# Performance work log

Hardware: AMD Instinct MI355X
Metric: run time of the kernel (lower is better)

The kernel has to match this reference:

```python
"""Hybrid interleaved decoder trunk: 2 layers, causal over all SEQ positions.

Layer i uses token mixer (i mod 2): 0 -> multi-head latent attention (DeepSeek-V3 style,
low-rank compressed q / kv, decoupled shared rotary key), 1 -> forgetting attention
(FoX style, data-dependent cumulative log-forget-gate logit bias, no positional encoding).
Each layer: macaron half-step SwiGLU -> token mixer -> macaron half-step SwiGLU ->
gated per-layer input embedding (Gemma-3n style). Pre-RMSNorm before every sub-layer,
per-head RMS QK-norm in both attention mixers.

Inputs:  x (BATCH, SEQ, D_MODEL) f32, p (DEPTH, BATCH, SEQ, 256) f32,
         positions (BATCH, SEQ) int32, plus stacked per-layer parameters.
Output:  (BATCH, SEQ, D_MODEL) residual stream after DEPTH layers.
"""
import jax, jax.numpy as jnp
from jax import lax

D_MODEL = 1024
BATCH = 2
SEQ = 16384
DEPTH = 2

PLE_DIM = 256
N_MIXERS = 2
D_FF = 2816
FFN_HALF = 0.5
MLA_HEADS = 16
MLA_Q_RANK = 512
MLA_KV_RANK = 256
MLA_NOPE = 64
MLA_ROPE = 32
MLA_V = 64
ROPE_THETA = 10000.0
FOX_HEADS = 16
FOX_HEAD_DIM = 64
Q_BLOCK = 128
EPS = 1e-6
N_MLA_LAYERS = (DEPTH + N_MIXERS - 1) // N_MIXERS
N_FOX_LAYERS = DEPTH // N_MIXERS


def rms_norm(x, g):
    xf = x.astype(jnp.float32)
    y = xf * lax.rsqrt(jnp.mean(xf * xf, axis=-1, keepdims=True) + EPS)
    return (y * g.astype(jnp.float32)).astype(x.dtype)


def swiglu(x, w_in, w_out):
    gate, up = jnp.split(x @ w_in, 2, axis=-1)
    return (jax.nn.silu(gate) * up) @ w_out


def rope(x, pos):
    r = x.shape[-1]
    inv_freq = ROPE_THETA ** (-jnp.arange(0, r, 2, dtype=jnp.float32) / r)
    ang = pos.astype(jnp.float32)[:, :, None, None] * inv_freq
    cos = jnp.cos(ang).astype(x.dtype)
    sin = jnp.sin(ang).astype(x.dtype)
    x1, x2 = jnp.split(x, 2, axis=-1)
    return jnp.concatenate([x1 * cos - x2 * sin, x1 * sin + x2 * cos], axis=-1)


def block_causal_attention(q, k, v, decay=None):
    """Causal softmax attention swept in Q_BLOCK-query blocks.
    q, k: (B, S, H, dk); v: (B, S, H, dv); decay: (B, S, H) inclusive cumsum of
    log forget gates or None. logit[t, s] += decay[t] - decay[s] (sum over s<j<=t)."""
    b, s, h, dk = q.shape
    dv = v.shape[-1]
    nb = s // Q_BLOCK
    scale = dk ** -0.5
    qb = q.reshape(b, nb, Q_BLOCK, h, dk).transpose(1, 0, 2, 3, 4)
    blk = jnp.arange(nb)
    k_pos = jnp.arange(s)
    c_k = None if decay is None else decay.transpose(0, 2, 1)

    def attend(qi, i, c_qi):
        logits = jnp.einsum('bqhd,bkhd->bhqk', qi, k).astype(jnp.float32) * scale
        if c_qi is not None:
            logits = logits + c_qi[:, :, :, None] - c_k[:, :, None, :]
        q_pos = i * Q_BLOCK + jnp.arange(Q_BLOCK)
        mask = k_pos[None, :] <= q_pos[:, None]
        logits = jnp.where(mask[None, None], logits, -jnp.inf)
        probs = jax.nn.softmax(logits, axis=-1)
        return jnp.einsum('bhqk,bkhd->bqhd', probs.astype(v.dtype), v)

    if decay is None:
        out = lax.map(lambda a: attend(a[0], a[1], None), (qb, blk))
    else:
        c_qb = decay.reshape(b, nb, Q_BLOCK, h).transpose(1, 0, 3, 2)
        out = lax.map(lambda a: attend(a[0], a[1], a[2]), (qb, blk, c_qb))
    return out.transpose(1, 0, 2, 3, 4).reshape(b, s, h, dv)


def mla_mixer(hn, pos, w_in, g_q_lat, w_uq, g_kv_lat, w_ukv, g_qn, g_kn, w_o):
    b, s, _ = hn.shape
    z = hn @ w_in
    c_q = z[..., :MLA_Q_RANK]
    c_kv = z[..., MLA_Q_RANK:MLA_Q_RANK + MLA_KV_RANK]
    k_pe = z[..., MLA_Q_RANK + MLA_KV_RANK:]
    q = (rms_norm(c_q, g_q_lat) @ w_uq).reshape(b, s, MLA_HEADS, MLA_NOPE + MLA_ROPE)
    kv = (rms_norm(c_kv, g_kv_lat) @ w_ukv).reshape(b, s, MLA_HEADS, MLA_NOPE + MLA_V)
    k_nope, v = kv[..., :MLA_NOPE], kv[..., MLA_NOPE:]
    k_pe_h = jnp.broadcast_to(k_pe[:, :, None, :], (b, s, MLA_HEADS, MLA_ROPE))
    k = jnp.concatenate([k_nope, k_pe_h], axis=-1)
    q = rms_norm(q, g_qn)
    k = rms_norm(k, g_kn)
    q = jnp.concatenate([q[..., :MLA_NOPE], rope(q[..., MLA_NOPE:], pos)], axis=-1)
    k = jnp.concatenate([k[..., :MLA_NOPE], rope(k[..., MLA_NOPE:], pos)], axis=-1)
    o = block_causal_attention(q, k, v)
    return o.reshape(b, s, MLA_HEADS * MLA_V) @ w_o


def fox_mixer(hn, w_in, b_f, g_qn, g_kn, w_o):
    b, s, _ = hn.shape
    hd = FOX_HEADS * FOX_HEAD_DIM
    z = hn @ w_in
    q = z[..., :hd].reshape(b, s, FOX_HEADS, FOX_HEAD_DIM)
    k = z[..., hd:2 * hd].reshape(b, s, FOX_HEADS, FOX_HEAD_DIM)
    v = z[..., 2 * hd:3 * hd].reshape(b, s, FOX_HEADS, FOX_HEAD_DIM)
    f_logit = z[..., 3 * hd:].astype(jnp.float32) + b_f.astype(jnp.float32)
    log_f = jax.nn.log_sigmoid(f_logit)
    decay = jnp.cumsum(log_f, axis=1)
    q = rms_norm(q, g_qn)
    k = rms_norm(k, g_kn)
    o = block_causal_attention(q, k, v, decay)
    return o.reshape(b, s, hd) @ w_o


def setup_inputs(seed: int = 0) -> dict:
    key = jax.random.key(seed)
    ks = iter(jax.random.split(key, 40))

    def dense(shape, fan_in):
        return jax.random.normal(next(ks), shape, jnp.float32) * (fan_in ** -0.5)

    def gain(shape):
        return 1.0 + 0.1 * jax.random.normal(next(ks), shape, jnp.float32)

    x = jax.random.normal(next(ks), (BATCH, SEQ, D_MODEL), jnp.float32)
    p = jax.random.normal(next(ks), (DEPTH, BATCH, SEQ, PLE_DIM), jnp.float32)
    positions = jnp.broadcast_to(jnp.arange(SEQ, dtype=jnp.int32), (BATCH, SEQ))
    na, nf = N_MLA_LAYERS, N_FOX_LAYERS
    fox_in = 3 * FOX_HEADS * FOX_HEAD_DIM + FOX_HEADS
    return {
        "x": x,
        "p": p,
        "positions": positions,
        "g_ffn1": gain((DEPTH, D_MODEL)),
        "g_mix": gain((DEPTH, D_MODEL)),
        "g_ffn2": gain((DEPTH, D_MODEL)),
        "g_ple": gain((DEPTH, D_MODEL)),
        "ffn1_w_in": dense((DEPTH, D_MODEL, 2 * D_FF), D_MODEL),
        "ffn1_w_out": dense((DEPTH, D_FF, D_MODEL), D_FF),
        "ffn2_w_in": dense((DEPTH, D_MODEL, 2 * D_FF), D_MODEL),
        "ffn2_w_out": dense((DEPTH, D_FF, D_MODEL), D_FF),
        "ple_w_proj": dense((DEPTH, PLE_DIM, D_MODEL), PLE_DIM),
        "ple_w_gate": dense((DEPTH, D_MODEL, D_MODEL), D_MODEL),
        "mla_w_in": dense((na, D_MODEL, MLA_Q_RANK + MLA_KV_RANK + MLA_ROPE), D_MODEL),
        "mla_g_q_lat": gain((na, MLA_Q_RANK)),
        "mla_w_uq": dense((na, MLA_Q_RANK, MLA_HEADS * (MLA_NOPE + MLA_ROPE)), MLA_Q_RANK),
        "mla_g_kv_lat": gain((na, MLA_KV_RANK)),
        "mla_w_ukv": dense((na, MLA_KV_RANK, MLA_HEADS * (MLA_NOPE + MLA_V)), MLA_KV_RANK),
        "mla_g_qn": gain((na, MLA_NOPE + MLA_ROPE)),
        "mla_g_kn": gain((na, MLA_NOPE + MLA_ROPE)),
        "mla_w_o": dense((na, MLA_HEADS * MLA_V, D_MODEL), MLA_HEADS * MLA_V),
        "fox_w_in": dense((nf, D_MODEL, fox_in), D_MODEL),
        "fox_b_f": jax.random.uniform(next(ks), (nf, FOX_HEADS), jnp.float32, 1.0, 4.0),
        "fox_g_qn": gain((nf, FOX_HEAD_DIM)),
        "fox_g_kn": gain((nf, FOX_HEAD_DIM)),
        "fox_w_o": dense((nf, FOX_HEADS * FOX_HEAD_DIM, D_MODEL), FOX_HEADS * FOX_HEAD_DIM),
    }


def reference(x, p, positions, g_ffn1, g_mix, g_ffn2, g_ple,
              ffn1_w_in, ffn1_w_out, ffn2_w_in, ffn2_w_out, ple_w_proj, ple_w_gate,
              mla_w_in, mla_g_q_lat, mla_w_uq, mla_g_kv_lat, mla_w_ukv,
              mla_g_qn, mla_g_kn, mla_w_o,
              fox_w_in, fox_b_f, fox_g_qn, fox_g_kn, fox_w_o):
    h = x
    for i in range(DEPTH):
        h = h + FFN_HALF * swiglu(rms_norm(h, g_ffn1[i]), ffn1_w_in[i], ffn1_w_out[i])
        hn = rms_norm(h, g_mix[i])
        j = i // N_MIXERS
        if i % N_MIXERS == 0:
            h = h + mla_mixer(hn, positions, mla_w_in[j], mla_g_q_lat[j], mla_w_uq[j],
                              mla_g_kv_lat[j], mla_w_ukv[j], mla_g_qn[j], mla_g_kn[j],
                              mla_w_o[j])
        else:
            h = h + fox_mixer(hn, fox_w_in[j], fox_b_f[j], fox_g_qn[j], fox_g_kn[j],
                              fox_w_o[j])
        h = h + FFN_HALF * swiglu(rms_norm(h, g_ffn2[i]), ffn2_w_in[i], ffn2_w_out[i])
        gate = jax.nn.sigmoid(rms_norm(h, g_ple[i]) @ ple_w_gate[i])
        h = h + gate * (p[i] @ ple_w_proj[i])
    return h
```

## Files before the change

### kernel.hip

```cpp
#include <hip/hip_runtime.h>
#include <hip/hip_cooperative_groups.h>
#include <cstdio>
#include <cstdint>
namespace cg = cooperative_groups;

#define LAS __attribute__((address_space(3)))
typedef unsigned short bf16_t;
typedef short bf16x8 __attribute__((ext_vector_type(8)));
typedef short s16x4 __attribute__((ext_vector_type(4)));
typedef float f32x4 __attribute__((ext_vector_type(4)));
typedef float f32x16 __attribute__((ext_vector_type(16)));
typedef unsigned u32x4 __attribute__((ext_vector_type(4)));
typedef unsigned u32x2 __attribute__((ext_vector_type(2)));

constexpr int DM = 1024, SEQ = 16384, NB = 2, T = NB * SEQ, DFF = 2816, PLE = 256, NH = 16;
constexpr float EPS = 1e-6f;
constexpr float LOG2E = 1.4426950408889634f;

__device__ __forceinline__ unsigned f2bf(float f) { unsigned u = __builtin_bit_cast(unsigned, f); return (u + 0x7fffu + ((u >> 16) & 1u)) >> 16; }
typedef float f32x2v_t __attribute__((ext_vector_type(2))); typedef __bf16 bf16x2v_t __attribute__((ext_vector_type(2)));
__device__ __forceinline__ unsigned pk2(float lo, float hi) { f32x2v_t v = {lo, hi}; bf16x2v_t b = __builtin_convertvector(v, bf16x2v_t); return __builtin_bit_cast(unsigned, b); }
__device__ __forceinline__ float bf2f(unsigned short b) { return __builtin_bit_cast(float, (unsigned)b << 16); }
__device__ __forceinline__ float bflo(unsigned w) { return __builtin_bit_cast(float, w << 16); }
__device__ __forceinline__ float bfhi(unsigned w) { return __builtin_bit_cast(float, w & 0xffff0000u); }
// ... 343 lines not shown
        for (int d0 = 0; d0 < NKC; ++d0)
#pragma unroll
            for (int j = 0; j < 4; ++j) { const unsigned w = (unsigned)(unsigned short)qr[d0][2 * j] | ((unsigned)(unsigned short)qr[d0][2 * j + 1] << 16); v[d0][2 * j] = bflo(w); v[d0][2 * j + 1] = bfhi(w); }
#pragma unroll
        for (int d0 = 0; d0 < NKC; ++d0)
#pragma unroll
            for (int j = 0; j < 8; ++j) ss += v[d0][j] * v[d0][j];
        { auto rr = __builtin_amdgcn_permlane32_swap(__float_as_uint(ss), __float_as_uint(ss), false, false); ss = __uint_as_float(rr[0]) + __uint_as_float(rr[1]); }
        const float rq = __builtin_amdgcn_rsqf(ss * (1.f / 96.f) + EPS) * (0.10206207261596577f * LOG2E);
#pragma unroll
        for (int d0 = 0; d0 < NKC; ++d0) { const f32x4 g0 = *(const f32x4*)(gqn + 16 * d0 + 8 * hi), g1 = *(const f32x4*)(gqn + 16 * d0 + 8 * hi + 4);
#pragma unroll
            for (int j = 0; j < 4; ++j) { v[d0][j] *= rq * g0[j]; v[d0][4 + j] *= rq * g1[j]; } }
        const float pf = (float)posp[rowbase + q0 + wid * 32 + r32];
#pragma unroll
        for (int j = 0; j < 8; ++j) { const float invf = exp2f(-(float)(8 * hi + j) * 0.8304820237218406f);
            const float ang = pf * invf; const double rev = (double)ang * 0.15915494309189535; const float fr = (float)(rev - __builtin_rint(rev));
            const float cs = __builtin_amdgcn_cosf(fr), sn = __builtin_amdgcn_sinf(fr);
            const float x1 = v[4][j], x2 = v[5][j]; v[4][j] = x1 * cs - x2 * sn; v[5][j] = x1 * sn + x2 * cs; }
#pragma unroll
        for (int d0 = 0; d0 < NKC; ++d0) { u32x4 w; w.x = cvtpk(v[d0][0], v[d0][1]); w.y = cvtpk(v[d0][2], v[d0][3]); w.z = cvtpk(v[d0][4], v[d0][5]); w.w = cvtpk(v[d0][6], v[d0][7]); qr[d0] = __builtin_bit_cast(bf16x8, w); }
    }
    const lds_cptr kp0 = (lds_cptr)shm3 + L_K + hi * 1024 + r32 * 16;
    const lds_cptr vp0 = (lds_cptr)shm3 + L_V + ((lane >> 4) & 1) * 32 + (lane & 3) * 8 + (4 * hi + ((lane & 15) >> 2)) * 64;
    float mhat = 0.f, l_reg = 0.f; f32x16 o0 = {}, o1 = {}; f32x16 negm = {};
    f32x16 pA0, pA1, pB0, pB1;
    const int qrel = wid * 32 + r32;
#define ATT_SB() __builtin_amdgcn_sched_barrier(0)
#define ATT_PIN(x) asm volatile("" : "+v"(x))
#define ATT_MFMA(a, b, c) __builtin_amdgcn_mfma_f32_32x32x16_bf16(a, b, c, 0, 0, 0)
#define ATT_NWAIT() do { if (wid < NX) ATT_WAIT_BAR(3); else ATT_WAIT_BAR(2); } while (0)
#define ATT_TOPW(t) do { if ((t) + 3 < NT) ATT_NWAIT(); else ATT_WAIT_BAR(0); } while (0)
#define ATT_TOPD(t) do { if ((t) + 4 < NT) ATT_DMA_K((t) + 4, (t) & 3); if ((t) + 2 < NT) ATT_DMA_V((t) + 2, ((t) + 2) % 3); } while (0)
#define ATT_MASK(C0, C1, tt) do { const int jb_ = (tt) - (NT - 4); if (jb_ >= 0) { const int kb_ = 64 * jb_ + 4 * hi; \
        _Pragma("unroll") for (int r = 0; r < 16; ++r) { const int kv = kb_ + (r & 3) + 8 * (r >> 2); if (kv > qrel) C0[r] = -INFINITY; if (kv + 32 > qrel) C1[r] = -INFINITY; } } } while (0)
#define ATT_MX3(a, b, c) __builtin_fmaxf(__builtin_fmaxf((a), (b)), (c))
#define ATT_ROWMAX(C0, C1, rm) do { float a_ = ATT_MX3(C0[0], C0[1], C1[0]), b_ = ATT_MX3(C0[2], C0[3], C1[1]); a_ = ATT_MX3(a_, C1[2], C1[3]); \
        _Pragma("unroll") for (int r = 4; r < 16; r += 4) { a_ = ATT_MX3(a_, C0[r], C0[r + 1]); b_ = ATT_MX3(b_, C0[r + 2], C0[r + 3]); a_ = ATT_MX3(a_, C1[r], C1[r + 1]); b_ = ATT_MX3(b_, C1[r + 2], C1[r + 3]); } \
        rm = __builtin_fmaxf(a_, b_); \
        auto rr_ = __builtin_amdgcn_permlane32_swap(__float_as_uint(rm), __float_as_uint(rm), false, false); rm = __builtin_fmaxf(__uint_as_float(rr_[0]), __uint_as_float(rr_[1])); } while (0)
#define ATT_PE(P0, P1, e) ((e) < 16 ? P0[(e) & 15] : P1[(e) & 15])
#define ATT_EXPE(P0, P1, e) do { if ((e) < 16) P0[(e) & 15] = __builtin_amdgcn_exp2f(P0[(e) & 15]); else P1[(e) & 15] = __builtin_amdgcn_exp2f(P1[(e) & 15]); } while (0)
#define ATT_PACK(P0, P1, i) pw[(i) >> 2][(i) & 3] = cvtpk(ATT_PE(P0, P1, 2 * (i)), ATT_PE(P0, P1, 2 * (i) + 1))
#define ATT_KRD(d) do { kfa[d] = *(const LAS bf16x8*)(kp_ + (d) * 2048); kfb[d] = *(const LAS bf16x8*)(kp_ + (d) * 2048 + 512); } while (0)
#define ATT_VRD(i) do { vfa[i] = vtr(vp_ + ((i) & 1) * 4096 + ((i) >> 1) * 1024); vfb[i] = vtr(vp_ + ((i) & 1) * 4096 + ((i) >> 1) * 1024 + 512); } while (0)
#define ATT_STEP(C0, C1, P0, P1, t, BAND) do { \
        ATT_TOPW(t); \
        const lds_cptr kp_ = kp0 + (((t) + 1) & 3) * KSLOT; const lds_cptr vp_ = vp0 + ((t) % 3) * VSLOT; \
        float sacc = 0.f; u32x4 pw[4]; bf16x8 kfa[NKC], kfb[NKC]; s16x4 vfa[8], vfb[8]; \
        ATT_KRD(0); if (NKC > 1) ATT_KRD(1); ATT_SB(); ATT_TOPD(t); ATT_SB(); \
        _Pragma("unroll") for (int d0 = 0; d0 < NKC; ++d0) { \
            _Pragma("unroll") for (int hh = 0; hh < 2; ++hh) { const int g = 2 * d0 + hh; \
                if (hh == 0) C0 = ATT_MFMA(kfa[d0], qr[d0], d0 == 0 ? negm : C0); else C1 = ATT_MFMA(kfb[d0], qr[d0], d0 == 0 ? negm : C1); \
                if (hh == 0 && d0 + 2 < NKC) ATT_KRD(d0 + 2); \
                if (hh == 1 && d0 == NKC - 2) ATT_VRD(0); \
                if (hh == 1 && d0 == NKC - 1) ATT_VRD(1); \
                _Pragma("unroll") for (int e = (g * 32) / NCH; e < ((g + 1) * 32) / NCH; ++e) ATT_EXPE(P0, P1, e); \
                ATT_PIN(P0); ATT_PIN(P1); \
                if (g == NCH - 1) { ATT_PACK(P0, P1, 0); ATT_PACK(P0, P1, 1); ATT_PACK(P0, P1, 2); ATT_PACK(P0, P1, 3); } \
                ATT_SB(); } } \
        if (BAND) ATT_MASK(C0, C1, (t) + 1); \
        float rm; ATT_ROWMAX(C0, C1, rm); \
        bool resc = false; float fsc = 1.f; \
        if (__any(rm > THR)) { const float dl = fmaxf(rm, 0.f); mhat += dl; \
            _Pragma("unroll") for (int r = 0; r < 16; ++r) { C0[r] -= dl; C1[r] -= dl; negm[r] = -mhat; } \
            fsc = __builtin_amdgcn_exp2f(-dl); if (hi == 0) wsf[r32] = fsc; resc = true; } \
        ATT_SB(); \
        _Pragma("unroll") for (int i = 0; i < 8; ++i) { const int ks = i >> 1, dh = i & 1; \
            const bf16x8 vf = (bf16x8){vfa[i][0], vfa[i][1], vfa[i][2], vfa[i][3], vfb[i][0], vfb[i][1], vfb[i][2], vfb[i][3]}; \
            if (dh == 0) o0 = ATT_MFMA(__builtin_bit_cast(bf16x8, pw[ks]), vf, o0); else o1 = ATT_MFMA(__builtin_bit_cast(bf16x8, pw[ks]), vf, o1); \
            if (i + 2 < 8) ATT_VRD(i + 2); \
            _Pragma("unroll") for (int e = 4 * i; e < 4 * i + 4; ++e) sacc += ATT_PE(P0, P1, e); \
            ATT_PIN(sacc); \
            if (i < 6) { ATT_PACK(P0, P1, 4 + 2 * i); ATT_PACK(P0, P1, 5 + 2 * i); } \
            ATT_SB(); } \
        l_reg += sacc; \
        if (resc) { l_reg *= fsc; asm volatile("s_waitcnt lgkmcnt(0)" ::: "memory"); \
            _Pragma("unroll") for (int r = 0; r < 16; ++r) { const float a_ = wsf[crow(r, hi)]; o0[r] *= a_; o1[r] *= a_; } } \
    } while (0)
#define ATT_STEPF(C0, C1, P0, P1, t, BAND) do { \
        ATT_TOPW(t); \
        const lds_cptr kp_ = kp0 + (((t) + 1) & 3) * KSLOT; const lds_cptr vp_ = vp0 + ((t) % 3) * VSLOT; const lds_cptr kn_ = kp0 + (((t) + 2) & 3) * KSLOT; \
        u32x4 pw[4]; bf16x8 kfa[NKC], kfb[NKC]; s16x4 vfa[8], vfb[8]; const f32x16 zero_ = {}; \
        kfa[0] = nka0; kfb[0] = nkb0; kfa[1] = nka1; kfb[1] = nkb1; ATT_TOPD(t); ATT_SB(); \
        _Pragma("unroll") for (int d0 = 0; d0 < NKC; ++d0) { \
            _Pragma("unroll") for (int hh = 0; hh < 2; ++hh) { const int g = 2 * d0 + hh; \
                if (hh == 0) C0 = ATT_MFMA(kfa[d0], qr[d0], d0 == 0 ? zero_ : C0); else C1 = ATT_MFMA(kfb[d0], qr[d0], d0 == 0 ? zero_ : C1); \
                if (hh == 0 && d0 + 2 < NKC) ATT_KRD(d0 + 2); \
                if (hh == 1 && d0 == NKC - 2) ATT_VRD(0); \
                if (hh == 1 && d0 == NKC - 1) ATT_VRD(1); \
                _Pragma("unroll") for (int e = (g * 32) / NCH; e < ((g + 1) * 32) / NCH; ++e) ATT_EXPE(P0, P1, e); \
                ATT_PIN(P0); ATT_PIN(P1); \
                if (g == NCH - 1) { ATT_PACK(P0, P1, 0); ATT_PACK(P0, P1, 1); ATT_PACK(P0, P1, 2); ATT_PACK(P0, P1, 3); } \
                ATT_SB(); } } \
        _Pragma("unroll") for (int i = 0; i < 8; ++i) { const int ks = i >> 1, dh = i & 1; \
            const bf16x8 vf = (bf16x8){vfa[i][0], vfa[i][1], vfa[i][2], vfa[i][3], vfb[i][0], vfb[i][1], vfb[i][2], vfb[i][3]}; \
            if (dh == 0) o0 = ATT_MFMA(__builtin_bit_cast(bf16x8, pw[ks]), vf, o0); else o1 = ATT_MFMA(__builtin_bit_cast(bf16x8, pw[ks]), vf, o1); \
            if (i + 2 < 8) ATT_VRD(i + 2); \
            if (i & 1) lacc = __builtin_amdgcn_mfma_f32_16x16x32_bf16(__builtin_bit_cast(bf16x8, pw[ks]), selB, lacc, 0, 0, 0); \
            if (i < 6) { ATT_PACK(P0, P1, 4 + 2 * i); ATT_PACK(P0, P1, 5 + 2 * i); } \
            if (i == 4 && (t) + 2 < NT) { nka0 = *(const LAS bf16x8*)(kn_); nkb0 = *(const LAS bf16x8*)(kn_ + 512); } \
            if (i == 5 && (t) + 2 < NT) { nka1 = *(const LAS bf16x8*)(kn_ + 2048); nkb1 = *(const LAS bf16x8*)(kn_ + 2048 + 512); } \
            ATT_SB(); } \
        if (BAND) ATT_MASK(C0, C1, (t) + 1); \
    } while (0)
    ATT_NWAIT();
    ATT_DMA_K(3, 3); ATT_DMA_V(1, 1);
    bf16x8 nka0 = {}, nkb0 = {}, nka1 = {}, nkb1 = {};
    f32x4 lacc = {0.f, 0.f, 0.f, 0.f};
    const short selv_ = ((lane & 15) == (lane >> 4)) ? (short)0x3f80 : (short)0;
    const bf16x8 selB = (bf16x8){selv_, selv_, selv_, selv_, selv_, selv_, selv_, selv_};
    { const lds_cptr kp_ = kp0;
      pA0 = negm; pA1 = negm;
#pragma unroll
      for (int d0 = 0; d0 < NKC; ++d0) { const bf16x8 k0 = *(const LAS bf16x8*)(kp_ + d0 * 2048), k1 = *(const LAS bf16x8*)(kp_ + d0 * 2048 + 512);
          pA0 = ATT_MFMA(k0, qr[d0], pA0); pA1 = ATT_MFMA(k1, qr[d0], pA1); }
      ATT_MASK(pA0, pA1, 0);
      if constexpr (!FIXREF) {
          float rm; ATT_ROWMAX(pA0, pA1, rm);
          mhat = rm;
#pragma unroll
          for (int r = 0; r < 16; ++r) { pA0[r] -= rm; pA1[r] -= rm; negm[r] = -mhat; } }
      if constexpr (FIXREF) { const lds_cptr kn_ = kp0 + KSLOT; nka0 = *(const LAS bf16x8*)(kn_); nkb0 = *(const LAS bf16x8*)(kn_ + 512); nka1 = *(const LAS bf16x8*)(kn_ + 2048); nkb1 = *(const LAS bf16x8*)(kn_ + 2048 + 512); } }
    if constexpr (FIXREF) {
        if (NT > 4) {
            for (int t = 0; t + 6 < NT; t += 2) {
                ATT_STEPF(pB0, pB1, pA0, pA1, t, false);
                ATT_STEPF(pA0, pA1, pB0, pB1, t + 1, false);
            }
            ATT_STEPF(pB0, pB1, pA0, pA1, NT - 6, false);
            ATT_STEPF(pA0, pA1, pB0, pB1, NT - 5, true);
        }
        ATT_STEPF(pB0, pB1, pA0, pA1, NT - 4, true);
        ATT_STEPF(pA0, pA1, pB0, pB1, NT - 3, true);
        ATT_STEPF(pB0, pB1, pA0, pA1, NT - 2, true);
    } else {
        if (NT > 4) {
            for (int t = 0; t + 6 < NT; t += 2) {
                ATT_STEP(pB0, pB1, pA0, pA1, t, false);
                ATT_STEP(pA0, pA1, pB0, pB1, t + 1, false);
            }
            ATT_STEP(pB0, pB1, pA0, pA1, NT - 6, false);
            ATT_STEP(pA0, pA1, pB0, pB1, NT - 5, true);
        }
        ATT_STEP(pB0, pB1, pA0, pA1, NT - 4, true);
        ATT_STEP(pA0, pA1, pB0, pB1, NT - 3, true);
        ATT_STEP(pB0, pB1, pA0, pA1, NT - 2, true);
    }
    { float sacc = 0.f; u32x4 pw[4];
#pragma unroll
      for (int r = 0; r < 16; ++r) { pB0[r] = __builtin_amdgcn_exp2f(pB0[r]); pB1[r] = __builtin_amdgcn_exp2f(pB1[r]); if constexpr (!FIXREF) sacc += pB0[r] + pB1[r]; }
      l_reg += sacc;
#pragma unroll
      for (int i = 0; i < 4; ++i) { pw[0][i] = cvtpk(pB0[2 * i], pB0[2 * i + 1]); pw[1][i] = cvtpk(pB0[8 + 2 * i], pB0[8 + 2 * i + 1]); pw[2][i] = cvtpk(pB1[2 * i], pB1[2 * i + 1]); pw[3][i] = cvtpk(pB1[8 + 2 * i], pB1[8 + 2 * i + 1]); }
      const lds_cptr vp = vp0 + ((NT - 1) % 3) * VSLOT;
#pragma unroll
      for (int ks = 0; ks < 4; ++ks) {
          const s16x4 a0 = vtr(vp + ks * 1024), a1 = vtr(vp + ks * 1024 + 512), c0 = vtr(vp + 4096 + ks * 1024), c1 = vtr(vp + 4096 + ks * 1024 + 512);
          const bf16x8 vf0 = (bf16x8){a0[0], a0[1], a0[2], a0[3], a1[0], a1[1], a1[2], a1[3]};
          const bf16x8 vf1 = (bf16x8){c0[0], c0[1], c0[2], c0[3], c1[0], c1[1], c1[2], c1[3]};
          const bf16x8 pa = __builtin_bit_cast(bf16x8, pw[ks]);
          if constexpr (FIXREF) lacc = __builtin_amdgcn_mfma_f32_16x16x32_bf16(pa, selB, lacc, 0, 0, 0);
          o0 = ATT_MFMA(pa, vf0, o0); o1 = ATT_MFMA(pa, vf1, o1); } }
    if constexpr (FIXREF) {
        f32x4 lt;
#pragma unroll
        for (int j = 0; j < 4; ++j) lt[j] = lacc[j] + __shfl_down(lacc[j], 2);
        if ((lane & 15) < 2) *(LAS f32x4*)(wsf + 32 + 16 * (lane & 15) + 4 * (lane >> 4)) = lt;
    } else {
        auto rr = __builtin_amdgcn_permlane32_swap(__float_as_uint(l_reg), __float_as_uint(l_reg), false, false); l_reg = __uint_as_float(rr[0]) + __uint_as_float(rr[1]);
        if (hi == 0) wsf[32 + r32] = l_reg;
    }
    asm volatile("s_waitcnt lgkmcnt(0)" ::: "memory");
    bf16_t* Ow = O + (rowbase + q0 + wid * 32) * 1024 + h * 64;
    { LAS bf16_t* stg = (LAS bf16_t*)(shm3 + L_OST) + wid * 2048;
#pragma unroll
      for (int r = 0; r < 16; ++r) { const int orow = crow(r, hi); const float rl = __builtin_amdgcn_rcpf(wsf[32 + orow]);
          stg[orow * 64 + r32] = (bf16_t)f2bf(o0[r] * rl); stg[orow * 64 + 32 + r32] = (bf16_t)f2bf(o1[r] * rl); }
      asm volatile("s_waitcnt lgkmcnt(0)" ::: "memory");
#pragma unroll
      for (int i = 0; i < 4; ++i) { const int row = i * 8 + (lane >> 3), ch = lane & 7; const u32x4 v = *(const LAS u32x4*)(stg + row * 64 + ch * 8); *(u32x4*)(Ow + (long)row * 1024 + ch * 8) = v; } }
    asm volatile("s_waitcnt vmcnt(0) lgkmcnt(0)\n\ts_barrier" ::: "memory");
#undef ATT_DMA
// ... 26 lines not shown
}


#define XB_TMO      128
#define XB_XCNT(j)  (256  + 64 * (j))
#define XB_XSUB(j)  (1280 + 64 * (j))
#define XB_XGEN(j)  (2304 + 64 * (j))
#define XB_TOP      3328
#define XB_TOPGEN   3392
#define XCD_BAR_WORDS 3456
#define XB_SPIN_CAP (1u << 20)
__device__ __forceinline__ unsigned xb_ld(unsigned* p)              { return __hip_atomic_load(p, __ATOMIC_RELAXED, __HIP_MEMORY_SCOPE_AGENT); }
__device__ __forceinline__ unsigned xb_add(unsigned* p, unsigned v) { return __hip_atomic_fetch_add(p, v, __ATOMIC_RELAXED, __HIP_MEMORY_SCOPE_AGENT); }
__device__ __forceinline__ unsigned xb_xcc_id() { return (unsigned)__builtin_amdgcn_s_getreg((3 << 11) | 20) & 0xFu; }
#define XB_SPIN(cond, bar) do { unsigned _sp = 0; while (cond) { __builtin_amdgcn_s_sleep(1); \
    if ((++_sp & 255u) == 0u) { if (xb_ld(&(bar)[XB_TMO])) break; if (_sp > XB_SPIN_CAP) { atomicAdd(&(bar)[XB_TMO], 1u); break; } } } } while (0)
struct XcdBarrier { unsigned* bar; unsigned x; volatile LAS unsigned* st; };
__device__ __forceinline__ XcdBarrier xcd_barrier_post(unsigned* bar, volatile LAS unsigned* st) {
    XcdBarrier b; b.bar = bar; b.x = xb_xcc_id(); b.st = st;
    if (threadIdx.x == 0) (void)xb_add(&bar[XB_XCNT(b.x)], 1u);
    return b;
}
__device__ __forceinline__ void xcd_barrier_complete(unsigned* bar, unsigned x, unsigned& nloc, unsigned& nx) {
    const unsigned G = gridDim.x * gridDim.y * gridDim.z;
    unsigned sum, cnt, mine, sp = 0u;
    for (;;) {
        sum = 0u; cnt = 0u; mine = 0u;
#pragma unroll
        for (unsigned j = 0; j < 16; ++j) { const unsigned c = xb_ld(&bar[XB_XCNT(j)]); sum += c; cnt += (c > 0u) ? 1u : 0u; mine = (j == x) ? c : mine; }
        if (sum == G) break;
        __builtin_amdgcn_s_sleep(1);
        if ((++sp & 255u) == 0u) { if (xb_ld(&bar[XB_TMO])) break; if (sp > XB_SPIN_CAP) { atomicAdd(&bar[XB_TMO], 1u); break; } }
    }
    nloc = mine > 0u ? mine : 1u; nx = cnt > 0u ? cnt : 1u;
}
__device__ __forceinline__ void xcd_barrier(const XcdBarrier& b) {
    asm volatile("s_waitcnt vmcnt(0)" ::: "memory");
    __syncthreads();
    if (threadIdx.x == 0) {
        unsigned* bar = b.bar;
        __builtin_amdgcn_s_waitcnt(0);
        unsigned nloc = b.st[0], nx = b.st[1];
        if (nloc == 0u) { xcd_barrier_complete(bar, b.x, nloc, nx); b.st[0] = nloc; b.st[1] = nx; }
        const unsigned old = xb_add(&bar[XB_XSUB(b.x)], 1u);
        const unsigned gen = old / nloc;
        if (old + 1u == (gen + 1u) * nloc) {
            __builtin_amdgcn_fence(__ATOMIC_RELEASE, "agent");
            asm volatile("s_waitcnt vmcnt(0)" ::: "memory");
            const unsigned og = xb_add(&bar[XB_TOP], 1u);
            const unsigned tg = og / nx;
            if (og + 1u == (tg + 1u) * nx) xb_add(&bar[XB_TOPGEN], 1u);
            else XB_SPIN(xb_ld(&bar[XB_TOPGEN]) == tg, bar);
            __builtin_amdgcn_fence(__ATOMIC_ACQUIRE, "agent");
            xb_add(&bar[XB_XGEN(b.x)], 1u);
            asm volatile("s_waitcnt vmcnt(0)" ::: "memory");
        } else {
            XB_SPIN(xb_ld(&bar[XB_XGEN(b.x)]) == gen, bar);
            __builtin_amdgcn_fence(__ATOMIC_ACQUIRE, "agent");
            asm volatile("s_waitcnt vmcnt(0)" ::: "memory");
        }
    }
    __syncthreads();
}

constexpr size_t MiB = 1u << 20;
constexpr size_t W_F1IN = 2 * MiB, W_F1OUT = W_F1IN + 22 * MiB, W_F2IN = W_F1OUT + 11 * MiB, W_F2OUT = W_F2IN + 22 * MiB;
constexpr size_t W_PG = W_F2OUT + 11 * MiB, W_PP = W_PG + 4 * MiB;
constexpr size_t W_MIN = W_PP + 1 * MiB, W_UQ = W_MIN + 2 * MiB, W_UKV = W_UQ + 2 * MiB, W_MO = W_UKV + 1 * MiB;
constexpr size_t W_FIN = W_MO + 2 * MiB, W_FO = W_FIN + 7 * MiB, W_END = W_FO + 2 * MiB;
static_assert(W_END <= 90 * MiB, "weights");
constexpr size_t WS_ST0 = 90 * MiB, WS_ST1 = 92 * MiB, WS_FLOG = 94 * MiB, WS_PB = 96 * MiB, WS_HB = 128 * MiB, WS_PP = 192 * MiB, WS_BIG = 256 * MiB, WS_NEED = 512 * MiB;
constexpr size_t WS_CG = 496 * MiB;
constexpr size_t WS_HB2 = 432 * MiB;
constexpr size_t WS_QM = WS_BIG, WS_KM = WS_BIG + 64 * MiB  , WS_V = WS_BIG + 160 * MiB  , WS_QA = WS_BIG + 224 * MiB;

enum { MAP_ID = 0, MAP_SWIGLU = 1, MAP_UQ = 2, MAP_UKV = 3, MAP_FOXIN = 4 };
__device__ __forceinline__ int col_map(int kind, int n, int Norig) {
    if (kind == MAP_SWIGLU) { const int pn = n >> 8, j = n & 255; return j < 128 ? 128 * pn + j : DFF + 128 * pn + (j - 128); }
    if (kind == MAP_UQ) { if (n < 1024) return (n >> 6) * 96 + (n & 63); const int q = n - 1024; return (q >> 5) * 96 + 64 + (q & 31); }
    if (kind == MAP_UKV) { if (n < 1024) return (n >> 6) * 128 + (n & 63); const int q = n - 1024; return (q >> 6) * 128 + 64 + (q & 63); }
    if (kind == MAP_FOXIN && n < 2048) { const int sec = n >> 10, ts = (n >> 8) & 3, j = n & 255; return sec * 1024 + (4 * ts + ((j >> 5) & 3)) * 64 + 32 * (j >> 7) + (j & 31); }
    return n < Norig ? n : -1;
}
__device__ __forceinline__ void tr_load(const float* W, int Norig, const float* g, int Npad, int kind, int item, int lane, f32x4 (&v)[8]) {
    const int nblk = Npad / 32, kb = item / nblk, nb = item % nblk, k0 = 64 * kb, n0 = 32 * nb;
    const int c4 = lane & 7, r8 = lane >> 3;
    const int oc = col_map(kind, n0 + 4 * c4, Norig);
#pragma unroll
    for (int i = 0; i < 8; ++i) { const int kk = 8 * i + r8; v[i] = (f32x4){0.f, 0.f, 0.f, 0.f};
        if (oc >= 0) { v[i] = *(const f32x4*)(W + (size_t)(k0 + kk) * Norig + oc); if (g) v[i] = v[i] * g[k0 + kk]; } }
}
__device__ __forceinline__ void tr_store(const f32x4 (&v)[8], bf16_t* WT, int K, int Npad, int item, LAS float* scr, int lane) {
    const int nblk = Npad / 32, kb = item / nblk, nb = item % nblk, k0 = 64 * kb, n0 = 32 * nb;
    const int c4 = lane & 7, r8 = lane >> 3;
#pragma unroll
    for (int i = 0; i < 8; ++i) { LAS float* d = scr + (8 * i + r8) * 33 + 4 * c4; d[0] = v[i][0]; d[1] = v[i][1]; d[2] = v[i][2]; d[3] = v[i][3]; }
    asm volatile("s_waitcnt lgkmcnt(0)" ::: "memory");
    const int c = lane & 7;
#pragma unroll
    for (int j = 0; j < 4; ++j) { const int n = (lane >> 3) + 8 * j; const LAS float* s = scr + (8 * c) * 33 + n;
        u32x4 o; o.x = pk2(s[0 * 33], s[1 * 33]); o.y = pk2(s[2 * 33], s[3 * 33]); o.z = pk2(s[4 * 33], s[5 * 33]); o.w = pk2(s[6 * 33], s[7 * 33]);
        *(u32x4*)(WT + (size_t)(n0 + n) * K + k0 + 8 * c) = o; }
    asm volatile("s_waitcnt lgkmcnt(0)" ::: "memory");
}

struct Args { const float* in[26]; float* out; unsigned char* ws; };
#ifndef REP_ATT
#define REP_ATT 1
#endif
#ifndef REP_PRO
#define REP_PRO 1
#endif
#ifndef REP_FFNIN
#define REP_FFNIN 1
#endif
#ifndef PH_MASK
#define PH_MASK 0xFFFF
#endif
#define PH(b) if constexpr ((PH_MASK >> (b)) & 1)

#define TRD(Wp, Kd, No, gp, WTp, Np, knd) if (!fnd_) { const int ni_ = ((Kd) / 64) * ((Np) / 32); if (r_ < ni_) { dW = Wp; dK = Kd; dNo = No; dg = gp; dWT = WTp; dNp = Np; dkind = knd; fnd_ = true; } else r_ -= ni_; }

__global__ void __launch_bounds__(512, 2) fwd_mega(Args a) {
    extern __shared__ __attribute__((aligned(16))) unsigned char lds[];
    cg::grid_group grid = cg::this_grid();
    LAS unsigned char* lds3 = (LAS unsigned char*)lds;
    int tid = threadIdx.x;
    const int G = gridDim.x, bx = blockIdx.x;
#define lane (tid & 63)
#define wave (__builtin_amdgcn_readfirstlane(tid >> 6))
#define gw (bx * 8 + wave)
#define NGW (G * 8)
    typedef __attribute__((address_space(4))) const Args* kargs_t;
    kargs_t ap = (kargs_t)__builtin_amdgcn_kernarg_segment_ptr();
    size_t st0_off = WS_ST0, st1_off = WS_ST1;
    volatile LAS unsigned* MISC = (volatile LAS unsigned*)(lds3 + 131072 + 320);
    if (threadIdx.x < 32) MISC[threadIdx.x] = 0u;
    __syncthreads();
    int att_grp;
    { const unsigned simd = (unsigned)__builtin_amdgcn_s_getreg((1 << 11) | (4 << 6) | 4) & 3u;
      unsigned rank = 0u; if ((threadIdx.x & 63) == 0) rank = __hip_atomic_fetch_add((LAS unsigned*)(lds3 + 131072 + 320 + 64) + simd, 1u, __ATOMIC_RELAXED, __HIP_MEMORY_SCOPE_WORKGROUP);
      att_grp = (int)(__builtin_amdgcn_readfirstlane(rank) & 1u); }
    const XcdBarrier xbar = xcd_barrier_post((unsigned*)ap->ws + 1024, MISC + 8);
#define LND() asm volatile("" : "+s"(ap), "+v"(tid))
#define ws ((unsigned char*)ap->ws)
#define out ((float*)ap->out)
#define xin ((const float*)ap->in[0])
#define pin ((const float*)ap->in[1])
#define pos ((const int*)ap->in[2])
#define AIN(i) ((const float*)ap->in[i])
#define hb ((bf16_t*)(ws + WS_HB))
#define hb2 ((bf16_t*)(ws + WS_HB2))
#define ppb ((bf16_t*)(ws + WS_PP))
#define pb ((bf16_t*)(ws + WS_PB))
#define st0 ((float*)(ws + st0_off))
#define st1 ((float*)(ws + st1_off))
#define flog ((float*)(ws + WS_FLOG))
#define cgl ((float*)(ws + WS_CG))
#define hid ((bf16_t*)(ws + WS_BIG))
#define qm ((bf16_t*)(ws + WS_QM))
#define km ((bf16_t*)(ws + WS_KM))
#define vv ((bf16_t*)(ws + WS_V))
#define qa ((bf16_t*)(ws + WS_QA))
#define zb ppb
#define ob ppb

    for (int rep_ = 0; rep_ < REP_PRO; ++rep_) { LND(); PH(0) {
        LAS float* scr = (LAS float*)(lds3 + wave * 16384);
        constexpr int NI_FIN = (1024 / 64) * (5632 / 32), NI_FOUT = (2816 / 64) * (1024 / 32), NI_G = (1024 / 64) * (1024 / 32), NI_P = (256 / 64) * (1024 / 32);
        constexpr int NI_MIN = NI_G, NI_UQ = (512 / 64) * (1536 / 32), NI_UKV = (256 / 64) * (2048 / 32), NI_FI = (1024 / 64) * (3328 / 32);
        constexpr int NITEMS = 2 * (2 * NI_FIN + 2 * NI_FOUT + NI_G + NI_P) + NI_MIN + NI_UQ + NI_UKV + NI_G + NI_FI + NI_G;
#define TR_DECODE(it_) \
        const float* dW = nullptr; const float* dg = nullptr; bf16_t* dWT = nullptr; int dK = 0, dNo = 0, dNp = 0, dkind = 0; int r_ = (it_); bool fnd_ = false; \
        for (int l = 0; l < 2; ++l) { \
            TRD(AIN(7) + (size_t)l * 1024 * 5632, 1024, 5632, AIN(3) + l * 1024, (bf16_t*)(ws + W_F1IN) + (size_t)l * 5632 * 1024, 5632, MAP_SWIGLU) \
            TRD(AIN(8) + (size_t)l * 2816 * 1024, 2816, 1024, (const float*)nullptr, (bf16_t*)(ws + W_F1OUT) + (size_t)l * 1024 * 2816, 1024, MAP_ID) \
            TRD(AIN(9) + (size_t)l * 1024 * 5632, 1024, 5632, AIN(5) + l * 1024, (bf16_t*)(ws + W_F2IN) + (size_t)l * 5632 * 1024, 5632, MAP_SWIGLU) \
            TRD(AIN(10) + (size_t)l * 2816 * 1024, 2816, 1024, (const float*)nullptr, (bf16_t*)(ws + W_F2OUT) + (size_t)l * 1024 * 2816, 1024, MAP_ID) \
            TRD(AIN(12) + (size_t)l * 1024 * 1024, 1024, 1024, AIN(6) + l * 1024, (bf16_t*)(ws + W_PG) + (size_t)l * 1024 * 1024, 1024, MAP_ID) \
            TRD(AIN(11) + (size_t)l * 256 * 1024, 256, 1024, (const float*)nullptr, (bf16_t*)(ws + W_PP) + (size_t)l * 1024 * 256, 1024, MAP_ID) \
        } \
        TRD(AIN(13), 1024, 800, AIN(4), (bf16_t*)(ws + W_MIN), 1024, MAP_ID) \
        TRD(AIN(15), 512, 1536, AIN(14), (bf16_t*)(ws + W_UQ), 1536, MAP_UQ) \
        TRD(AIN(17), 256, 2048, AIN(16), (bf16_t*)(ws + W_UKV), 2048, MAP_UKV) \
        TRD(AIN(20), 1024, 1024, (const float*)nullptr, (bf16_t*)(ws + W_MO), 1024, MAP_ID) \
        TRD(AIN(21), 1024, 3088, AIN(4) + 1024, (bf16_t*)(ws + W_FIN), 3328, MAP_FOXIN) \
        TRD(AIN(25), 1024, 1024, (const float*)nullptr, (bf16_t*)(ws + W_FO), 1024, MAP_ID)
        if (gw < NITEMS) {
            int it = gw;
            f32x4 va[8]; bf16_t* cWT; int cK, cNp, cr;
            { TR_DECODE(it) tr_load(dW, dNo, dg, dNp, dkind, r_, lane, va); cWT = dWT; cK = dK; cNp = dNp; cr = r_; }
            for (;;) {
                const int nx = it + NGW; const bool hn = nx < NITEMS;
                f32x4 vb[8]; bf16_t* nWT = cWT; int nK = cK, nNp = cNp, nr = cr;
                if (hn) { TR_DECODE(nx) tr_load(dW, dNo, dg, dNp, dkind, r_, lane, vb); nWT = dWT; nK = dK; nNp = dNp; nr = r_; }
                tr_store(va, cWT, cK, cNp, cr, scr, lane);
                if (!hn) break;
#pragma unroll
                for (int i = 0; i < 8; ++i) va[i] = vb[i];
                cWT = nWT; cK = nK; cNp = nNp; cr = nr; it = nx;
            }
        }
#undef TR_DECODE
#pragma unroll 2
        for (int m = gw; m < T; m += NGW) {
            const f32x4* xr = (const f32x4*)(xin + (size_t)m * DM) + lane; float s = 0.f;
            unsigned long long* o8 = (unsigned long long*)(hb + (size_t)m * DM) + lane;
#pragma unroll
            for (int j = 0; j < 4; ++j) { const f32x4 v = xr[64 * j]; s += (v[0] * v[0] + v[1] * v[1]) + (v[2] * v[2] + v[3] * v[3]);
                o8[64 * j] = (unsigned long long)pk2(v[0], v[1]) | ((unsigned long long)pk2(v[2], v[3]) << 32); }
#pragma unroll
            for (int o = 1; o < 64; o <<= 1) s += __shfl_xor(s, o);
            if (lane < 16) st0[(size_t)m * 16 + lane] = lane == 0 ? s : 0.f;
        }
#pragma unroll 8
        for (int m = gw; m < 2 * T; m += NGW) {
            const f32x4 v = *((const f32x4*)(pin + (size_t)m * PLE) + lane);
            *((unsigned long long*)(pb + (size_t)m * PLE) + lane) = (unsigned long long)pk2(v[0], v[1]) | ((unsigned long long)pk2(v[2], v[3]) << 32);
        }
    }
    }
    grid.sync();

    using pg8::Gemm; using pg8::StaticOrder; using pg8::RowStat; using pg8::EpiBf16; using pg8::EpiSwiGLU; using pg8::EpiRes;
    typedef EpiRes<false> EpiResN; typedef EpiRes<true> EpiResP; typedef EpiBf16<true, true, false> EpiBfMin; typedef EpiBf16<true, false, false> EpiBfUp; typedef EpiBf16<true, false, true> EpiBfFox; typedef EpiBf16<false, false, false> EpiBfPlain;
#define RUN_GEMM(EPI, ALIGN, Aptr, lda_, Bptr, Mm, Nn, Kk, E) do { int k_ = Kk, n_ = Nn, l_ = lda_; asm volatile("" : "+s"(k_), "+s"(n_), "+s"(l_)); Gemm g_{Aptr, Bptr, Mm, n_, k_, l_}; StaticOrder S_; S_.init(Mm, n_, G, bx); \
        pg8::gemm_phase<EPI, ALIGN, true>(lds3, g_, S_, E); } while (0)

#pragma unroll 1
    for (int l = 0; l < 2; ++l) {
        for (int rep_ = 0; rep_ < REP_FFNIN; ++rep_) { LND(); PH(1) { EpiSwiGLU E{hid, DFF, RowStat{st0, 0xFu, 1.f / DM}};
          RUN_GEMM(EpiSwiGLU, true, (l == 0 ? hb : hb2), DM, (const bf16_t*)(ws + W_F1IN) + (size_t)l * 5632 * 1024, T, 2 * DFF, DM, E); } }
        xcd_barrier(xbar);
        LND(); PH(2) { EpiResN E{l == 0 ? xin : (const float*)out, out, hb, st1, 0.5f, nullptr, RowStat{nullptr, 0u, 0.f}};
          RUN_GEMM(EpiResN, true, hid, DFF, (const bf16_t*)(ws + W_F1OUT) + (size_t)l * 1024 * 2816, T, DM, DFF, E); }
        xcd_barrier(xbar);
        if (l == 0) {
            LND(); PH(3) { EpiBfMin E{zb, zb, zb, DM, DM, -1, RowStat{st1, 0xFu, 1.f / DM}, st0, nullptr, nullptr, -1, nullptr, nullptr, nullptr};
              RUN_GEMM(EpiBfMin, true, hb, DM, (const bf16_t*)(ws + W_MIN), T, 1024, DM, E); }
            xcd_barrier(xbar);
            LND(); PH(10) { EpiBfUp E{qm, qa, qa, 1024, 512, -1, RowStat{st0, 0x3u, 1.f / 512}, nullptr, nullptr, nullptr, -1, nullptr, nullptr, nullptr};
              RUN_GEMM(EpiBfUp, true, zb, DM, (const bf16_t*)(ws + W_UQ), T, 1536, 512, E); }
            LND(); PH(11) { EpiBfUp E{hb, hb, vv, 1024, 1024, 1, RowStat{st0, 0x4u, 1.f / 256}, nullptr, nullptr, nullptr, -1, nullptr, nullptr, nullptr};
              RUN_GEMM(EpiBfUp, true, zb + 512, DM, (const bf16_t*)(ws + W_UKV), T, 2048, 256, E); }
            xcd_barrier(xbar);
            LND(); PH(4) {
                const float* gq = AIN(18); const float* gk = AIN(19);
                const int head = lane >> 2, part = lane & 3;
                float gqr[32], gkr[32];
#pragma unroll
                for (int i = 0; i < 32; ++i) { gqr[i] = part < 3 ? gq[part * 32 + i] : 0.f; gkr[i] = part < 3 ? gk[part * 32 + i] : 0.f; }
                const float C2 = 0.10206207261596577f * LOG2E;
                for (int m = gw; m < T; m += NGW) {
                    float cs[16], sn[16];
                    { const float pf = (float)pos[m];
#pragma unroll
                      for (int i = 0; i < 16; ++i) { const float invf = __builtin_bit_cast(float, __builtin_bit_cast(unsigned, exp2f(-(float)i * 0.8304820237218406f)));
                          const float ang = pf * invf; const double rev = (double)ang * 0.15915494309189535; const float fr = (float)(rev - __builtin_rint(rev));
                          cs[i] = __builtin_amdgcn_cosf(fr); sn[i] = __builtin_amdgcn_sinf(fr); } }
#pragma unroll
                    for (int qk = 1; qk < 2; ++qk) {
                        bf16_t* src;
                        if (qk == 0) src = part < 2 ? qm + (size_t)m * 1024 + head * 64 + part * 32 : qa + (size_t)m * 512 + head * 32;
                        else src = part < 2 ? hb + (size_t)m * 1024 + head * 64 + part * 32 : zb + (size_t)m * 1024 + 768;
                        float v[32];
                        u32x4 w[4];
#pragma unroll
                        for (int i = 0; i < 4; ++i) w[i] = part < 3 ? *(const u32x4*)(src + 8 * i) : (u32x4){0u, 0u, 0u, 0u};
                        float ss = 0.f;
#pragma unroll
                        for (int i = 0; i < 4; ++i)
#pragma unroll
                            for (int j = 0; j < 4; ++j) { v[8 * i + 2 * j] = bflo(w[i][j]); v[8 * i + 2 * j + 1] = bfhi(w[i][j]); }
#pragma unroll
                        for (int i = 0; i < 32; ++i) ss += v[i] * v[i];
                        ss += __shfl_xor(ss, 1); ss += __shfl_xor(ss, 2);
                        const float rstd = __builtin_amdgcn_rsqf(ss * (1.f / 96.f) + EPS) * (qk == 0 ? C2 : 1.f);
#pragma unroll
                        for (int i = 0; i < 32; ++i) v[i] = v[i] * rstd * (qk == 0 ? gqr[i] : gkr[i]);
                        if (part == 2) {
#pragma unroll
                            for (int i = 0; i < 16; ++i) { const float x1 = v[i], x2 = v[16 + i]; v[i] = x1 * cs[i] - x2 * sn[i]; v[16 + i] = x1 * sn[i] + x2 * cs[i]; }
                        }
                        bf16_t* dst = src; size_t dstep = 8;
                        if (qk == 1) { const int bb = m >> 14, sq = m & (SEQ - 1);
                            dst = km + ((size_t)((bb * NH + head) * (SEQ / 64) + (sq >> 6))) * (12 * 512) + (part * 4) * 512 + (sq & 63) * 8; dstep = 512; }
// ... 128 lines not shown
```

Measured before the change: 5.283 ms.

## Move attention K/V DMA issue into PV loop; drop transpose load prefetch

```diff
diff --git a/kernel.hip b/kernel.hip
--- a/kernel.hip
+++ b/kernel.hip
@@ -449,7 +449,7 @@
         ATT_TOPW(t); \
         const lds_cptr kp_ = kp0 + (((t) + 1) & 3) * KSLOT; const lds_cptr vp_ = vp0 + ((t) % 3) * VSLOT; const lds_cptr kn_ = kp0 + (((t) + 2) & 3) * KSLOT; \
         u32x4 pw[4]; bf16x8 kfa[NKC], kfb[NKC]; s16x4 vfa[8], vfb[8]; const f32x16 zero_ = {}; \
-        kfa[0] = nka0; kfb[0] = nkb0; kfa[1] = nka1; kfb[1] = nkb1; ATT_TOPD(t); ATT_SB(); \
+        kfa[0] = nka0; kfb[0] = nkb0; kfa[1] = nka1; kfb[1] = nkb1; \
         _Pragma("unroll") for (int d0 = 0; d0 < NKC; ++d0) { \
             _Pragma("unroll") for (int hh = 0; hh < 2; ++hh) { const int g = 2 * d0 + hh; \
                 if (hh == 0) C0 = ATT_MFMA(kfa[d0], qr[d0], d0 == 0 ? zero_ : C0); else C1 = ATT_MFMA(kfb[d0], qr[d0], d0 == 0 ? zero_ : C1); \
@@ -466,6 +466,8 @@
             if (i + 2 < 8) ATT_VRD(i + 2); \
             if (i & 1) lacc = __builtin_amdgcn_mfma_f32_16x16x32_bf16(__builtin_bit_cast(bf16x8, pw[ks]), selB, lacc, 0, 0, 0); \
             if (i < 6) { ATT_PACK(P0, P1, 4 + 2 * i); ATT_PACK(P0, P1, 5 + 2 * i); } \
+            if (i == 6) { if ((t) + 4 < NT) ATT_DMA_K((t) + 4, (t) & 3); } \
+            if (i == 7) { if ((t) + 2 < NT) ATT_DMA_V((t) + 2, ((t) + 2) % 3); } \
             if (i == 4 && (t) + 2 < NT) { nka0 = *(const LAS bf16x8*)(kn_); nkb0 = *(const LAS bf16x8*)(kn_ + 512); } \
             if (i == 5 && (t) + 2 < NT) { nka1 = *(const LAS bf16x8*)(kn_ + 2048); nkb1 = *(const LAS bf16x8*)(kn_ + 2048 + 512); } \
             ATT_SB(); } \
@@ -658,19 +660,14 @@
     if (kind == MAP_FOXIN && n < 2048) { const int sec = n >> 10, ts = (n >> 8) & 3, j = n & 255; return sec * 1024 + (4 * ts + ((j >> 5) & 3)) * 64 + 32 * (j >> 7) + (j & 31); }
     return n < Norig ? n : -1;
 }
-__device__ __forceinline__ void tr_load(const float* W, int Norig, const float* g, int Npad, int kind, int item, int lane, f32x4 (&v)[8]) {
+__device__ __forceinline__ void transpose_item(const float* W, int K, int Norig, const float* g, bf16_t* WT, int Npad, int kind, LAS float* scr, int item, int lane) {
     const int nblk = Npad / 32, kb = item / nblk, nb = item % nblk, k0 = 64 * kb, n0 = 32 * nb;
     const int c4 = lane & 7, r8 = lane >> 3;
     const int oc = col_map(kind, n0 + 4 * c4, Norig);
 #pragma unroll
-    for (int i = 0; i < 8; ++i) { const int kk = 8 * i + r8; v[i] = (f32x4){0.f, 0.f, 0.f, 0.f};
-        if (oc >= 0) { v[i] = *(const f32x4*)(W + (size_t)(k0 + kk) * Norig + oc); if (g) v[i] = v[i] * g[k0 + kk]; } }
-}
-__device__ __forceinline__ void tr_store(const f32x4 (&v)[8], bf16_t* WT, int K, int Npad, int item, LAS float* scr, int lane) {
-    const int nblk = Npad / 32, kb = item / nblk, nb = item % nblk, k0 = 64 * kb, n0 = 32 * nb;
-    const int c4 = lane & 7, r8 = lane >> 3;
-#pragma unroll
-    for (int i = 0; i < 8; ++i) { LAS float* d = scr + (8 * i + r8) * 33 + 4 * c4; d[0] = v[i][0]; d[1] = v[i][1]; d[2] = v[i][2]; d[3] = v[i][3]; }
+    for (int i = 0; i < 8; ++i) { const int kk = 8 * i + r8; f32x4 v = {0.f, 0.f, 0.f, 0.f};
+        if (oc >= 0) { v = *(const f32x4*)(W + (size_t)(k0 + kk) * Norig + oc); if (g) v = v * g[k0 + kk]; }
+        LAS float* d = scr + kk * 33 + 4 * c4; d[0] = v[0]; d[1] = v[1]; d[2] = v[2]; d[3] = v[3]; }
     asm volatile("s_waitcnt lgkmcnt(0)" ::: "memory");
     const int c = lane & 7;
 #pragma unroll
@@ -695,7 +692,7 @@
 #endif
 #define PH(b) if constexpr ((PH_MASK >> (b)) & 1)
 
-#define TRD(Wp, Kd, No, gp, WTp, Np, knd) if (!fnd_) { const int ni_ = ((Kd) / 64) * ((Np) / 32); if (r_ < ni_) { dW = Wp; dK = Kd; dNo = No; dg = gp; dWT = WTp; dNp = Np; dkind = knd; fnd_ = true; } else r_ -= ni_; }
+#define TR(Wp, Kd, No, gp, WTp, Np, kind) do { const int ni_ = ((Kd) / 64) * ((Np) / 32); if (r < ni_) { transpose_item(Wp, Kd, No, gp, WTp, Np, kind, scr, r, lane); goto next_item; } r -= ni_; } while (0)
 
 __global__ void __launch_bounds__(512, 2) fwd_mega(Args a) {
     extern __shared__ __attribute__((aligned(16))) unsigned char lds[];
@@ -746,38 +743,24 @@
         constexpr int NI_FIN = (1024 / 64) * (5632 / 32), NI_FOUT = (2816 / 64) * (1024 / 32), NI_G = (1024 / 64) * (1024 / 32), NI_P = (256 / 64) * (1024 / 32);
         constexpr int NI_MIN = NI_G, NI_UQ = (512 / 64) * (1536 / 32), NI_UKV = (256 / 64) * (2048 / 32), NI_FI = (1024 / 64) * (3328 / 32);
         constexpr int NITEMS = 2 * (2 * NI_FIN + 2 * NI_FOUT + NI_G + NI_P) + NI_MIN + NI_UQ + NI_UKV + NI_G + NI_FI + NI_G;
-#define TR_DECODE(it_) \
-        const float* dW = nullptr; const float* dg = nullptr; bf16_t* dWT = nullptr; int dK = 0, dNo = 0, dNp = 0, dkind = 0; int r_ = (it_); bool fnd_ = false; \
-        for (int l = 0; l < 2; ++l) { \
-            TRD(AIN(7) + (size_t)l * 1024 * 5632, 1024, 5632, AIN(3) + l * 1024, (bf16_t*)(ws + W_F1IN) + (size_t)l * 5632 * 1024, 5632, MAP_SWIGLU) \
-            TRD(AIN(8) + (size_t)l * 2816 * 1024, 2816, 1024, (const float*)nullptr, (bf16_t*)(ws + W_F1OUT) + (size_t)l * 1024 * 2816, 1024, MAP_ID) \
-            TRD(AIN(9) + (size_t)l * 1024 * 5632, 1024, 5632, AIN(5) + l * 1024, (bf16_t*)(ws + W_F2IN) + (size_t)l * 5632 * 1024, 5632, MAP_SWIGLU) \
-            TRD(AIN(10) + (size_t)l * 2816 * 1024, 2816, 1024, (const float*)nullptr, (bf16_t*)(ws + W_F2OUT) + (size_t)l * 1024 * 2816, 1024, MAP_ID) \
-            TRD(AIN(12) + (size_t)l * 1024 * 1024, 1024, 1024, AIN(6) + l * 1024, (bf16_t*)(ws + W_PG) + (size_t)l * 1024 * 1024, 1024, MAP_ID) \
-            TRD(AIN(11) + (size_t)l * 256 * 1024, 256, 1024, (const float*)nullptr, (bf16_t*)(ws + W_PP) + (size_t)l * 1024 * 256, 1024, MAP_ID) \
-        } \
-        TRD(AIN(13), 1024, 800, AIN(4), (bf16_t*)(ws + W_MIN), 1024, MAP_ID) \
-        TRD(AIN(15), 512, 1536, AIN(14), (bf16_t*)(ws + W_UQ), 1536, MAP_UQ) \
-        TRD(AIN(17), 256, 2048, AIN(16), (bf16_t*)(ws + W_UKV), 2048, MAP_UKV) \
-        TRD(AIN(20), 1024, 1024, (const float*)nullptr, (bf16_t*)(ws + W_MO), 1024, MAP_ID) \
-        TRD(AIN(21), 1024, 3088, AIN(4) + 1024, (bf16_t*)(ws + W_FIN), 3328, MAP_FOXIN) \
-        TRD(AIN(25), 1024, 1024, (const float*)nullptr, (bf16_t*)(ws + W_FO), 1024, MAP_ID)
-        if (gw < NITEMS) {
-            int it = gw;
-            f32x4 va[8]; bf16_t* cWT; int cK, cNp, cr;
-            { TR_DECODE(it) tr_load(dW, dNo, dg, dNp, dkind, r_, lane, va); cWT = dWT; cK = dK; cNp = dNp; cr = r_; }
-            for (;;) {
-                const int nx = it + NGW; const bool hn = nx < NITEMS;
-                f32x4 vb[8]; bf16_t* nWT = cWT; int nK = cK, nNp = cNp, nr = cr;
-                if (hn) { TR_DECODE(nx) tr_load(dW, dNo, dg, dNp, dkind, r_, lane, vb); nWT = dWT; nK = dK; nNp = dNp; nr = r_; }
-                tr_store(va, cWT, cK, cNp, cr, scr, lane);
-                if (!hn) break;
-#pragma unroll
-                for (int i = 0; i < 8; ++i) va[i] = vb[i];
-                cWT = nWT; cK = nK; cNp = nNp; cr = nr; it = nx;
+        for (int it = gw; it < NITEMS; it += NGW) {
+            int r = it;
+            for (int l = 0; l < 2; ++l) {
+                TR(AIN(7) + (size_t)l * 1024 * 5632, 1024, 5632, AIN(3) + l * 1024, (bf16_t*)(ws + W_F1IN) + (size_t)l * 5632 * 1024, 5632, MAP_SWIGLU);
+                TR(AIN(8) + (size_t)l * 2816 * 1024, 2816, 1024, (const float*)nullptr, (bf16_t*)(ws + W_F1OUT) + (size_t)l * 1024 * 2816, 1024, MAP_ID);
+                TR(AIN(9) + (size_t)l * 1024 * 5632, 1024, 5632, AIN(5) + l * 1024, (bf16_t*)(ws + W_F2IN) + (size_t)l * 5632 * 1024, 5632, MAP_SWIGLU);
+                TR(AIN(10) + (size_t)l * 2816 * 1024, 2816, 1024, (const float*)nullptr, (bf16_t*)(ws + W_F2OUT) + (size_t)l * 1024 * 2816, 1024, MAP_ID);
+                TR(AIN(12) + (size_t)l * 1024 * 1024, 1024, 1024, AIN(6) + l * 1024, (bf16_t*)(ws + W_PG) + (size_t)l * 1024 * 1024, 1024, MAP_ID);
+                TR(AIN(11) + (size_t)l * 256 * 1024, 256, 1024, (const float*)nullptr, (bf16_t*)(ws + W_PP) + (size_t)l * 1024 * 256, 1024, MAP_ID);
             }
-        }
-#undef TR_DECODE
+            TR(AIN(13), 1024, 800, AIN(4), (bf16_t*)(ws + W_MIN), 1024, MAP_ID);
+            TR(AIN(15), 512, 1536, AIN(14), (bf16_t*)(ws + W_UQ), 1536, MAP_UQ);
+            TR(AIN(17), 256, 2048, AIN(16), (bf16_t*)(ws + W_UKV), 2048, MAP_UKV);
+            TR(AIN(20), 1024, 1024, (const float*)nullptr, (bf16_t*)(ws + W_MO), 1024, MAP_ID);
+            TR(AIN(21), 1024, 3088, AIN(4) + 1024, (bf16_t*)(ws + W_FIN), 3328, MAP_FOXIN);
+            TR(AIN(25), 1024, 1024, (const float*)nullptr, (bf16_t*)(ws + W_FO), 1024, MAP_ID);
+            next_item:;
+        }
 #pragma unroll 2
         for (int m = gw; m < T; m += NGW) {
             const f32x4* xr = (const f32x4*)(xin + (size_t)m * DM) + lane; float s = 0.f;
```

After: 5.206 ms. About the same (-1.5%).
